# Optimization experiments

Measured on AMD Instinct MI355X. Metric: run time of the kernel, lower is better.

## Reference

```python
import math
import jax, jax.numpy as jnp
from jax import lax

D_MODEL = 1024
BATCH = 8
SEQ = 4096
DEPTH = 2

GRID_W = 64
CTX_LEN = 256
N_MOD = 6
EPS = 1e-6
ATTN_WIDTH = D_MODEL // 2
LRU_WIDTH = D_MODEL // 4
SGU_WIDTH = D_MODEL - ATTN_WIDTH - LRU_WIDTH
ATTN_HEADS = 4
ATTN_V_DIM = ATTN_WIDTH // ATTN_HEADS
ATTN_QK_DIM = ATTN_V_DIM // 2
ROPE_AXIS_DIM = ATTN_QK_DIM // 2
ROPE_THETA = 10000.0
Q_BLOCK = 128
LRU_HEADS = 4
LRU_BLOCK = LRU_WIDTH // LRU_HEADS
CONV_WIDTH = 4
CONV_PAD_L = 1
LRU_C = 8.0
SGU_GROUPS = 4
SGU_GROUP_DIM = SGU_WIDTH // SGU_GROUPS
CHUNK = 128
FFN_HIDDEN = -(-8 * D_MODEL // (3 * 256)) * 256
Q0 = 0
K0 = ATTN_WIDTH
V0 = 2 * ATTN_WIDTH
LX0 = 3 * ATTN_WIDTH
LG0 = LX0 + LRU_WIDTH
SU0 = LG0 + LRU_WIDTH
SV0 = SU0 + SGU_WIDTH
PROJ_WIDTH = SV0 + SGU_WIDTH


def rmsnorm(x, g):
    xf = x.astype(jnp.float32)
    y = xf * lax.rsqrt(jnp.mean(xf * xf, axis=-1, keepdims=True) + EPS)
    return (y * g).astype(x.dtype)


def modulate(h, shift, scale):
    return h * (1 + scale) + shift


def axial_rope_tables(t_len):
    rows = t_len // GRID_W
    row = jnp.repeat(jnp.arange(rows), GRID_W).astype(jnp.float32)
    col = jnp.tile(jnp.arange(GRID_W), rows).astype(jnp.float32)
    n = ROPE_AXIS_DIM // 2
    inv = ROPE_THETA ** (-jnp.arange(n, dtype=jnp.float32) / n)
    ang_r = row[:, None] * inv[None, :]
    ang_c = col[:, None] * inv[None, :]
    return (jnp.cos(ang_r), jnp.sin(ang_r), jnp.cos(ang_c), jnp.sin(ang_c))


def _rotate(x, cos, sin):
    n = x.shape[-1] // 2
    x1, x2 = x[..., :n], x[..., n:]
    cos = cos[None, :, None, :]
    sin = sin[None, :, None, :]
    return jnp.concatenate([x1 * cos - x2 * sin, x1 * sin + x2 * cos], axis=-1)


def apply_rope(x, tabs):
    cr, sr, cc, sc = tabs
    xr = _rotate(x[..., :ROPE_AXIS_DIM], cr, sr)
    xc = _rotate(x[..., ROPE_AXIS_DIM:], cc, sc)
    return jnp.concatenate([xr, xc], axis=-1).astype(x.dtype)


def diff_attention(q1, q2, k1, k2, v, lam):
    scale = ATTN_QK_DIM ** -0.5
    s1 = jnp.einsum('bqhd,bkhd->bhqk', q1, k1).astype(jnp.float32) * scale
    s2 = jnp.einsum('bqhd,bkhd->bhqk', q2, k2).astype(jnp.float32) * scale
    w = jax.nn.softmax(s1, axis=-1) - lam * jax.nn.softmax(s2, axis=-1)
    return jnp.einsum('bhqk,bkhe->bqhe', w.astype(v.dtype), v)


def attention_mixer(pl, pc, lam_q, lam_k, g_attn, lam_init, tabs, need_ctx):
    B, T = pl.shape[0], pl.shape[1]
    Tc = pc.shape[1]
    H2 = 2 * ATTN_HEADS
    ql = apply_rope(pl[..., Q0:K0].reshape(B, T, H2, ATTN_QK_DIM), tabs)
    kl = apply_rope(pl[..., K0:V0].reshape(B, T, H2, ATTN_QK_DIM), tabs)
    vl = pl[..., V0:LX0].reshape(B, T, ATTN_HEADS, ATTN_V_DIM)
    qc = pc[..., Q0:K0].reshape(B, Tc, H2, ATTN_QK_DIM)
    kc = pc[..., K0:V0].reshape(B, Tc, H2, ATTN_QK_DIM)
    vc = pc[..., V0:LX0].reshape(B, Tc, ATTN_HEADS, ATTN_V_DIM)
    lq = lam_q.astype(jnp.float32)
    lk = lam_k.astype(jnp.float32)
    lam = jnp.exp(jnp.sum(lq[0] * lk[0])) - jnp.exp(jnp.sum(lq[1] * lk[1])) + lam_init
    k1 = jnp.concatenate([kc[:, :, 0::2], kl[:, :, 0::2]], axis=1)
    k2 = jnp.concatenate([kc[:, :, 1::2], kl[:, :, 1::2]], axis=1)
    v = jnp.concatenate([vc, vl], axis=1)
    nb = T // Q_BLOCK
    qb = ql.reshape(B, nb, Q_BLOCK, H2, ATTN_QK_DIM).swapaxes(0, 1)
    ol = lax.map(lambda q: diff_attention(q[:, :, 0::2], q[:, :, 1::2], k1, k2, v, lam), qb)
    ol = ol.swapaxes(0, 1).reshape(B, T, ATTN_HEADS, ATTN_V_DIM)

    def post(o):
        o = rmsnorm(o, g_attn) * (1.0 - lam_init)
        return o.reshape(o.shape[0], o.shape[1], ATTN_WIDTH)

    yl = post(ol)
    yc = None
    if need_ctx:
        oc = diff_attention(qc[:, :, 0::2], qc[:, :, 1::2], kc[:, :, 0::2], kc[:, :, 1::2], vc, lam)
        yc = post(oc)
    return yl, yc


def short_conv(x, w, b):
    T = x.shape[1]
    xp = jnp.pad(x, ((0, 0), (CONV_PAD_L, CONV_WIDTH - 1 - CONV_PAD_L), (0, 0)))
    return sum(xp[:, k:k + T] * w[k] for k in range(CONV_WIDTH)) + b


def block_diag(x, w):
    B, T = x.shape[0], x.shape[1]
    xh = x.reshape(B, T, LRU_HEADS, LRU_BLOCK)
    return jnp.einsum('bthi,hij->bthj', xh, w).reshape(B, T, LRU_WIDTH)


def _combine(e1, e2):
    a1, b1 = e1
    a2, b2 = e2
    return a1 * a2, a2 * b1 + b2


def linear_scan(a, bt, h0, reverse):
    idx = -1 if reverse else 0
    bt = bt.at[:, idx].add(a[:, idx] * h0)
    _, h = lax.associative_scan(_combine, (a, bt), reverse=reverse, axis=1)
    return h


def rglru_direction(xc, w_a, b_a, w_x, b_x, lam, h0, reverse):
    xf = xc.astype(jnp.float32)
    r = jax.nn.sigmoid(block_diag(xf, w_a) + b_a)
    i = jax.nn.sigmoid(block_diag(xf, w_x) + b_x)
    log_a = -LRU_C * r * jax.nn.softplus(-lam)
    a = jnp.exp(log_a)
    bt = jnp.sqrt(jnp.maximum(-jnp.expm1(2.0 * log_a), 0.0)) * (i * xf)
    h = linear_scan(a, bt, h0, reverse)
    final = h[:, 0] if reverse else h[:, -1]
    return h, final


def rglru_mixer(pl, pc, conv_w, conv_b, w_a, b_a, w_x, b_x, lam, need_ctx):
    cl = short_conv(pl[..., LX0:LG0], conv_w, conv_b)
    cc = short_conv(pc[..., LX0:LG0], conv_w, conv_b)
    B = pl.shape[0]
    h0 = jnp.zeros((B, LRU_WIDTH), jnp.float32)
    hl_sum = 0
    hc_sum = 0
    for d, rev in enumerate((False, True)):
        h_c, s_c = rglru_direction(cc, w_a[d], b_a[d], w_x[d], b_x[d], lam[d], h0, rev)
        h_l, _ = rglru_direction(cl, w_a[d], b_a[d], w_x[d], b_x[d], lam[d], s_c, rev)
        hl_sum = hl_sum + h_l
        hc_sum = hc_sum + h_c
    yl = hl_sum.astype(pl.dtype) * jax.nn.gelu(pl[..., LG0:SU0])
    yc = hc_sum.astype(pc.dtype) * jax.nn.gelu(pc[..., LG0:SU0]) if need_ctx else None
    return yl, yc


def sgu_mixer(p, g, w_s, b_s):
    B, T = p.shape[0], p.shape[1]
    u = jax.nn.gelu(p[..., SU0:SV0])
    v = jax.nn.gelu(p[..., SV0:PROJ_WIDTH])
    vn = rmsnorm(v.reshape(B, T, SGU_GROUPS, SGU_GROUP_DIM), g.reshape(SGU_GROUPS, SGU_GROUP_DIM))
    vc = vn.reshape(B, T // CHUNK, CHUNK, SGU_GROUPS, SGU_GROUP_DIM)
    m = jnp.einsum('gpq,bnqgc->bnpgc', w_s, vc) + b_s.T[:, :, None]
    return u * m.reshape(B, T, SGU_WIDTH)


def swiglu(h, wg, wu, wd):
    return (jax.nn.silu(h @ wg) * (h @ wu)) @ wd


def setup_inputs(seed: int = 0) -> dict:
    key = jax.random.key(seed)
    ks = jax.random.split(key, 28)
    f32 = jnp.float32
    L = DEPTH

    def nrm(k, shape, s):
        return jax.random.normal(k, shape, f32) * s

    u = jax.random.uniform(ks[16], (L, 2, LRU_WIDTH), f32, 0.9, 0.999)
    sig = u ** (1.0 / LRU_C)
    lru_lambda = jnp.log(sig) - jnp.log1p(-sig)
    return {
        'x': nrm(ks[0], (BATCH, SEQ, D_MODEL), 1.0),
        'c': nrm(ks[1], (BATCH, D_MODEL), 1.0),
        'ctx': nrm(ks[2], (BATCH, CTX_LEN, D_MODEL), 1.0),
        'c_ctx': nrm(ks[3], (D_MODEL,), 1.0),
        'w_ada': nrm(ks[4], (L, D_MODEL, N_MOD * D_MODEL), 0.5 * D_MODEL ** -0.5),
        'b_ada': nrm(ks[5], (L, N_MOD * D_MODEL), 0.02),
        'g_norm1': 1.0 + nrm(ks[6], (L, D_MODEL), 0.02),
        'g_norm2': 1.0 + nrm(ks[7], (L, D_MODEL), 0.02),
        'w_in': nrm(ks[8], (L, D_MODEL, PROJ_WIDTH), D_MODEL ** -0.5),
        'lam_q': nrm(ks[9], (L, 2, ATTN_QK_DIM), 0.1),
        'lam_k': nrm(ks[10], (L, 2, ATTN_QK_DIM), 0.1),
        'g_attn': 1.0 + nrm(ks[11], (L, ATTN_V_DIM), 0.02),
        'conv_w': nrm(ks[12], (L, CONV_WIDTH, LRU_WIDTH), CONV_WIDTH ** -0.5),
        'conv_b': nrm(ks[13], (L, LRU_WIDTH), 0.02),
        'w_rg_a': nrm(ks[14], (L, 2, LRU_HEADS, LRU_BLOCK, LRU_BLOCK), LRU_BLOCK ** -0.5),
        'b_rg_a': nrm(ks[15], (L, 2, LRU_WIDTH), 0.02),
        'w_rg_x': nrm(ks[17], (L, 2, LRU_HEADS, LRU_BLOCK, LRU_BLOCK), LRU_BLOCK ** -0.5),
        'b_rg_x': nrm(ks[18], (L, 2, LRU_WIDTH), 0.02),
        'lru_lambda': lru_lambda,
        'g_sgu': 1.0 + nrm(ks[19], (L, SGU_WIDTH), 0.02),
        'w_spatial': nrm(ks[20], (L, SGU_GROUPS, CHUNK, CHUNK), CHUNK ** -0.5),
        'b_spatial': 1.0 + nrm(ks[21], (L, SGU_GROUPS, CHUNK), 0.02),
        'w_out': nrm(ks[22], (L, D_MODEL, D_MODEL), D_MODEL ** -0.5),
        'w_ffn_gate': nrm(ks[23], (L, D_MODEL, FFN_HIDDEN), D_MODEL ** -0.5),
        'w_ffn_up': nrm(ks[24], (L, D_MODEL, FFN_HIDDEN), D_MODEL ** -0.5),
        'w_ffn_down': nrm(ks[25], (L, FFN_HIDDEN, D_MODEL), FFN_HIDDEN ** -0.5),
        'g_final': 1.0 + nrm(ks[26], (D_MODEL,), 0.02),
    }


def reference(x, c, ctx, c_ctx, w_ada, b_ada, g_norm1, g_norm2, w_in, lam_q, lam_k, g_attn,
              conv_w, conv_b, w_rg_a, b_rg_a, w_rg_x, b_rg_x, lru_lambda, g_sgu, w_spatial,
              b_spatial, w_out, w_ffn_gate, w_ffn_up, w_ffn_down, g_final):
    S = x.shape[1]
    tabs = axial_rope_tables(S)
    xl, xc = x, ctx
    for l in range(DEPTH):
        last = l == DEPTH - 1
        lam_init = 0.8 - 0.6 * math.exp(-0.3 * l)
        mod_l = jnp.split((jax.nn.silu(c) @ w_ada[l] + b_ada[l])[:, None, :], N_MOD, axis=-1)
        mod_c = jnp.split(jax.nn.silu(c_ctx) @ w_ada[l] + b_ada[l], N_MOD, axis=-1)
        hl = modulate(rmsnorm(xl, g_norm1[l]), mod_l[0], mod_l[1])
        hc = modulate(rmsnorm(xc, g_norm1[l]), mod_c[0], mod_c[1])
        pl = hl @ w_in[l]
        pc = hc @ w_in[l]
        al, ac = attention_mixer(pl, pc, lam_q[l], lam_k[l], g_attn[l], lam_init, tabs, not last)
        rl, rc = rglru_mixer(pl, pc, conv_w[l], conv_b[l], w_rg_a[l], b_rg_a[l], w_rg_x[l],
                             b_rg_x[l], lru_lambda[l], not last)
        sl = sgu_mixer(pl, g_sgu[l], w_spatial[l], b_spatial[l])
        xl = xl + mod_l[2] * (jnp.concatenate([al, rl, sl], axis=-1) @ w_out[l])
        hl2 = modulate(rmsnorm(xl, g_norm2[l]), mod_l[3], mod_l[4])
        xl = xl + mod_l[5] * swiglu(hl2, w_ffn_gate[l], w_ffn_up[l], w_ffn_down[l])
        if not last:
            sc = sgu_mixer(pc, g_sgu[l], w_spatial[l], b_spatial[l])
            xc = xc + mod_c[2] * (jnp.concatenate([ac, rc, sc], axis=-1) @ w_out[l])
            hc2 = modulate(rmsnorm(xc, g_norm2[l]), mod_c[3], mod_c[4])
            xc = xc + mod_c[5] * swiglu(hc2, w_ffn_gate[l], w_ffn_up[l], w_ffn_down[l])
    return rmsnorm(xl, g_final)
```

## Files before the change

kernel.hip:

```cpp
#include <hip/hip_runtime.h>
#include <hip/hip_cooperative_groups.h>
#include <cstdio>
#include <cstdint>
namespace cg = cooperative_groups;

#ifndef MK_SINGLE
#define MK_SINGLE 1
#endif
#ifndef PH_MASK
#define PH_MASK 0xFFFF
#endif
#define EN(k) (((PH_MASK) >> (k)) & 1)
#ifndef PROBE_NDUP
#define PROBE_NDUP 0
#define PROBE_DUP0 0
#define PROBE_DUPSTEP 6
#endif
#ifndef PROBE_ATTREP
#define PROBE_ATTREP 1
#endif
#ifndef ATT_VAR
#define ATT_VAR 0
#endif

// ... 259 lines not shown
                        for (int n = 0; n < 2; ++n) { f32x4 t = v[bj][n]; t.x = gelu_tanh(t.x); t.y = gelu_tanh(t.y); t.z = gelu_tanh(t.z); t.w = gelu_tanh(t.w); v[bj][n] = t; }
                }
                bf16_t* rp = P + row * PW + colb;
#pragma unroll
                for (int bj = 0; bj < 2; ++bj)
#pragma unroll
                    for (int n = 0; n < 2; ++n) { u32x2 w; w.x = cvtpk(v[bj][n].x, v[bj][n].y); w.y = cvtpk(v[bj][n].z, v[bj][n].w); *(u32x2*)(rp + bj * 128 + n * 16) = w; }
            }
        }
    }
};
struct EpiSwiGLU {
    static constexpr bool PERM = true, AFTER_DRAIN = false;
    bf16_t* H; const float* rowss; const float* sW;
    __device__ __forceinline__ void operator()(const f32x4 (&acc)[2][2][4][2], const pg8::Unit& u, int wr, int wc, int fr, int fq) const {
        const int b = u.pm / 17, j17 = u.pm - b * 17; const int ms = (j17 == 0) ? 8 : b;
        const int colb = wc * 32 + 8 * fq;
        f32x4 bg[2], bu[2];
#pragma unroll
        for (int n = 0; n < 2; ++n) { bg[n] = *(const f32x4*)(sW + ms * NF + u.pn * 256 + colb + 4 * n); bu[n] = *(const f32x4*)(sW + ms * NF + u.pn * 256 + 128 + colb + 4 * n); }
        float rstd_[2][4]; rows_rstd(rowss, u.pm, wr, fr, rstd_);
#pragma unroll
        for (int ai = 0; ai < 2; ++ai)
#pragma unroll
            for (int m = 0; m < 4; ++m) {
                const int rt = ai * 128 + wr * 64 + m * 16 + fr; const size_t row = (size_t)u.pm * 256 + rt;
                const float rstd = rstd_[ai][m];
                f32x4 hm[2];
#pragma unroll
                for (int n = 0; n < 2; ++n) { const f32x4 g = acc[ai][0][m][n] * rstd + bg[n], up = acc[ai][1][m][n] * rstd + bu[n];
                    hm[n].x = silu_f(g.x) * up.x; hm[n].y = silu_f(g.y) * up.y; hm[n].z = silu_f(g.z) * up.z; hm[n].w = silu_f(g.w) * up.w; }
                u32x4 w; w.x = cvtpk(hm[0].x, hm[0].y); w.y = cvtpk(hm[0].z, hm[0].w); w.z = cvtpk(hm[1].x, hm[1].y); w.w = cvtpk(hm[1].z, hm[1].w);
                *(u32x4*)(H + row * FH + u.pn * 128 + colb) = w;
            }
    }
};
template <int MODE> struct EpiRes {
    static constexpr bool PERM = true, AFTER_DRAIN = false;
    const float* xin_lat; const float* xin_ctx; float* xo_lat; float* xo_ctx;
    const float* gate; const float* gp; const float* scp;
    const float* gn; const float* scn; bf16_t* A; float* rowss; int write_a;
    __device__ __forceinline__ void operator()(const f32x4 (&acc)[2][2][4][2], const pg8::Unit& u, int wr, int wc, int fr, int fq) const {
        const int b = u.pm / 17, j17 = u.pm - b * 17; const bool ctx = (j17 == 0); const int ms = ctx ? 8 : b;
        const float* xi = ctx ? xin_ctx + (size_t)b * CTXL * DM : xin_lat + ((size_t)b * SEQ + (size_t)(j17 - 1) * 256) * DM;
        float* xo = ctx ? xo_ctx + (size_t)b * CTXL * DM : xo_lat + ((size_t)b * SEQ + (size_t)(j17 - 1) * 256) * DM;
        const int colb = u.pn * 256 + wc * 32 + 8 * fq;
        float ss[2][4];
#pragma unroll
        for (int ai = 0; ai < 2; ++ai)
#pragma unroll
            for (int m = 0; m < 4; ++m) ss[ai][m] = 0.f;
#pragma unroll
        for (int bj = 0; bj < 2; ++bj) {
            const int col = colb + bj * 128;
            f32x4 gv[2], fc[2], rf[2];
#pragma unroll
            for (int n = 0; n < 2; ++n) { gv[n] = *(const f32x4*)(gate + ms * NMOD + col + 4 * n);
                if (write_a) fc[n] = *(const f32x4*)(gn + col + 4 * n) * (*(const f32x4*)(scn + ms * NMOD + col + 4 * n) + 1.f); else fc[n] = (f32x4){0.f, 0.f, 0.f, 0.f};
                if (MODE == 1) { const f32x4 f = *(const f32x4*)(gp + col + 4 * n) * (*(const f32x4*)(scp + ms * NMOD + col + 4 * n) + 1.f);
                    rf[n].x = __builtin_amdgcn_rcpf(f.x); rf[n].y = __builtin_amdgcn_rcpf(f.y); rf[n].z = __builtin_amdgcn_rcpf(f.z); rf[n].w = __builtin_amdgcn_rcpf(f.w); } }
#pragma unroll
            for (int ai = 0; ai < 2; ++ai) {
                f32x4 xl[4][2];
#pragma unroll
                for (int m = 0; m < 4; ++m) { const int rt = ai * 128 + wr * 64 + m * 16 + fr;
                    if (MODE == 0) { const unsigned xo4 = ((unsigned)rt * DM + (unsigned)col) * 4u;
#pragma unroll
                        for (int n = 0; n < 2; ++n) xl[m][n] = *(const f32x4*)((const char*)xi + (xo4 + 16u * n)); }
                    else { const u32x4 w = *(const u32x4*)((const char*)A + (((unsigned)u.pm * 256u + (unsigned)rt) * DM + (unsigned)col) * 2u);
                        xl[m][0] = (f32x4){bflo(w.x), bfhi(w.x), bflo(w.y), bfhi(w.y)} * rf[0]; xl[m][1] = (f32x4){bflo(w.z), bfhi(w.z), bflo(w.w), bfhi(w.w)} * rf[1]; } }
                asm volatile("" ::: "memory");
#pragma unroll
                for (int m = 0; m < 4; ++m) {
                    const int rt = ai * 128 + wr * 64 + m * 16 + fr;
                    const unsigned xo4 = ((unsigned)rt * DM + (unsigned)col) * 4u;
                    f32x4 xv[2];
#pragma unroll
                    for (int n = 0; n < 2; ++n) { xv[n] = xl[m][n] + gv[n] * acc[ai][bj][m][n];
                        if (MODE == 1) *(f32x4*)((char*)xo + (xo4 + 16u * n)) = xv[n];
                        ss[ai][m] += (xv[n].x * xv[n].x + xv[n].y * xv[n].y) + (xv[n].z * xv[n].z + xv[n].w * xv[n].w); }
                    if (write_a) { const f32x4 a0 = xv[0] * fc[0], a1 = xv[1] * fc[1];
                        u32x4 w; w.x = cvtpk(a0.x, a0.y); w.y = cvtpk(a0.z, a0.w); w.z = cvtpk(a1.x, a1.y); w.w = cvtpk(a1.z, a1.w);
                        *(u32x4*)((char*)A + (((unsigned)u.pm * 256u + (unsigned)rt) * DM + (unsigned)col) * 2u) = w; }
                }
            }
        }
#pragma unroll
        for (int ai = 0; ai < 2; ++ai)
#pragma unroll
            for (int m = 0; m < 4; ++m) { float s = ss[ai][m]; s += __shfl_xor(s, 16); s += __shfl_xor(s, 32);
                if (fq == 0) rowss[((size_t)u.pm * 256 + ai * 128 + wr * 64 + m * 16 + fr) * 16 + u.pn * 4 + wc] = s; }
    }
};
namespace att {
using s16x4 = __attribute__((ext_vector_type(4))) short;
using f32x16 = __attribute__((ext_vector_type(16))) float;
constexpr int SHM_V = 16384, SHM_K = 8192, OFF_V = 0, OFF_K = 32768, OFF_WS = 49152, OFF_ST = 51200, LDS_TOTAL = OFF_ST + 65536;
constexpr float SCALE = 0.125f, THR = 8.f;
#define KSWZ(row, colB) ((row) * 128 + ((colB) ^ (((row) & 7) << 4)))
#define SBAR() __builtin_amdgcn_sched_barrier(0)
__device__ __forceinline__ int crow(int r, int hi) { return (r & 3) + 8 * (r >> 2) + 4 * hi; }
__device__ __forceinline__ void partialSM(f32x16& p0, f32x16& p1, float& m_reg, float& mn, float& alpha) {
  constexpr float C = SCALE * 1.4426950408889634f;
  float pmax = p0[0];
#pragma unroll
  for (int r = 1; r < 16; ++r) pmax = fmaxf(pmax, p0[r]);
#pragma unroll
  for (int r = 0; r < 16; ++r) pmax = fmaxf(pmax, p1[r]);
  { auto rr = __builtin_amdgcn_permlane32_swap(__float_as_uint(pmax), __float_as_uint(pmax), false, false);
    pmax = fmaxf(__uint_as_float(rr[0]), __uint_as_float(rr[1])); }
  if (__builtin_expect(__all(pmax - m_reg <= THR / SCALE), 1)) { mn = m_reg; alpha = 1.f; }
  else { mn = fmaxf(m_reg, pmax); alpha = __builtin_amdgcn_exp2f((m_reg - mn) * C); m_reg = mn; }
  const float mnC = -mn * C;
#pragma unroll
  for (int r = 0; r < 16; ++r) p0[r] = fmaf(p0[r], C, mnC);
#pragma unroll
  for (int r = 0; r < 16; ++r) p1[r] = fmaf(p1[r], C, mnC);
#pragma unroll
  for (int r = 0; r < 16; ++r) p0[r] = __builtin_amdgcn_exp2f(p0[r]);
}
__device__ __forceinline__ void finishSM(f32x16& p0, f32x16& p1, float alpha, float& l_reg, bf16x8& pa0, bf16x8& pa1, bf16x8& pa2, bf16x8& pa3) {
#pragma unroll
  for (int r = 0; r < 16; ++r) p1[r] = __builtin_amdgcn_exp2f(p1[r]);
  float ps = 0;
#pragma unroll
  for (int r = 0; r < 16; ++r) ps += p0[r];
#pragma unroll
  for (int r = 0; r < 16; ++r) ps += p1[r];
  { auto rr = __builtin_amdgcn_permlane32_swap(__float_as_uint(ps), __float_as_uint(ps), false, false);
    ps = __uint_as_float(rr[0]) + __uint_as_float(rr[1]); }
  l_reg = l_reg * alpha + ps;
#define PK4(P, BASE, OUT) do { unsigned a0 = cvtpk(P[BASE + 0], P[BASE + 1]), a1 = cvtpk(P[BASE + 2], P[BASE + 3]);   \
    unsigned b0 = cvtpk(P[BASE + 4], P[BASE + 5]), b1 = cvtpk(P[BASE + 6], P[BASE + 7]);                              \
    auto r0 = __builtin_amdgcn_permlane32_swap(a0, b0, false, false); auto r1 = __builtin_amdgcn_permlane32_swap(a1, b1, false, false); \
    u32x4 w = {r0[0], r1[0], r0[1], r1[1]}; OUT = *reinterpret_cast<bf16x8*>(&w); } while (0)
  PK4(p0, 0, pa0); PK4(p0, 8, pa1); PK4(p1, 0, pa2); PK4(p1, 8, pa3);
#undef PK4
}
__device__ __forceinline__ void qkt(f32x16& p0, f32x16& p1, const char* Ks, const bf16x8* qr, int r32, int hi) {
  p0 = f32x16{}; p1 = f32x16{};
#pragma unroll
  for (int d0 = 0; d0 < 4; ++d0) { const int cb = d0 * 32 + hi * 16;
    const bf16x8 b0 = *reinterpret_cast<const bf16x8*>(Ks + KSWZ(r32, cb));
    const bf16x8 b1 = *reinterpret_cast<const bf16x8*>(Ks + KSWZ(32 + r32, cb));
    p0 = __builtin_amdgcn_mfma_f32_32x32x16_bf16(b0, qr[d0], p0, 0, 0, 0);
    p1 = __builtin_amdgcn_mfma_f32_32x32x16_bf16(b1, qr[d0], p1, 0, 0, 0); }
}
__device__ __forceinline__ int v_st(int k, int c) { const int kk = (k & ~0xC) | ((k & 4) << 1) | ((k & 8) >> 1); return ((kk >> 3) * 4 + (c >> 5)) * 512 + ((kk & 7) * 32 + (c & 31)) * 2; }
__device__ __forceinline__ int v_rd_base(int lane) { return ((lane & 3) << 3) | (((lane >> 2) & 3) << 6) | (((lane >> 4) & 1) << 5) | (((lane >> 5) & 1) << 8); }
constexpr int v_rd_off(int d0, int ks, int half) { return d0 * 512 + ks * 4096 + half * 2048; }
template <int OFF> __device__ __forceinline__ s16x4 tr_read(int vb) {
  s16x4 r; asm volatile("ds_read_b64_tr_b16 %0, %1 offset:%2" : "=&v"(r) : "v"(vb), "i"(OFF) : "memory"); return r;
}
template <int D0> __device__ __forceinline__ void pv_one(f32x16& od, int vb, bf16x8 pa0, bf16x8 pa1, bf16x8 pa2, bf16x8 pa3) {
  const s16x4 l0 = tr_read<v_rd_off(D0, 0, 0)>(vb), h0 = tr_read<v_rd_off(D0, 0, 1)>(vb), l1 = tr_read<v_rd_off(D0, 1, 0)>(vb), h1 = tr_read<v_rd_off(D0, 1, 1)>(vb);
  const s16x4 l2 = tr_read<v_rd_off(D0, 2, 0)>(vb), h2 = tr_read<v_rd_off(D0, 2, 1)>(vb), l3 = tr_read<v_rd_off(D0, 3, 0)>(vb), h3 = tr_read<v_rd_off(D0, 3, 1)>(vb);
  asm volatile("s_waitcnt lgkmcnt(0)" ::: "memory"); SBAR();
#define PK(L, H) (bf16x8){L[0], L[1], L[2], L[3], H[0], H[1], H[2], H[3]}
  od = __builtin_amdgcn_mfma_f32_32x32x16_bf16(pa0, PK(l0, h0), od, 0, 0, 0);
  od = __builtin_amdgcn_mfma_f32_32x32x16_bf16(pa1, PK(l1, h1), od, 0, 0, 0);
  od = __builtin_amdgcn_mfma_f32_32x32x16_bf16(pa2, PK(l2, h2), od, 0, 0, 0);
  od = __builtin_amdgcn_mfma_f32_32x32x16_bf16(pa3, PK(l3, h3), od, 0, 0, 0);
#undef PK
}
__device__ __forceinline__ void pv_d0(f32x16* o, int vb, bf16x8 pa0, bf16x8 pa1, bf16x8 pa2, bf16x8 pa3) {
  pv_one<0>(o[0], vb, pa0, pa1, pa2, pa3); pv_one<1>(o[1], vb, pa0, pa1, pa2, pa3); pv_one<2>(o[2], vb, pa0, pa1, pa2, pa3); pv_one<3>(o[3], vb, pa0, pa1, pa2, pa3);
}
__device__ __forceinline__ void attn_unit(char* lds, const bf16_t* __restrict__ P, bf16_t* __restrict__ Y, int b, int h, int qb, float lam, const float* __restrict__ gattn, float oscale) {
  int tid_ = threadIdx.x; asm volatile("" : "+v"(tid_));
  const int tid = tid_, wid = tid >> 6, lane = tid & 63, r32 = lane & 31, hi = lane >> 5;
  const unsigned rowb = (unsigned)b * TB, q0 = rowb + (unsigned)qb * 256;
  const int seq = (qb == 0) ? CTXL : TB, NT = seq / 64;
  char* V_lds = lds + OFF_V; char* K_lds = lds + OFF_K;
  float* ws = (float*)(lds + OFF_WS) + wid * 64; float* li_l = ws; float* al_l = ws + 32;
  unsigned* stash = (unsigned*)(lds + OFF_ST) + wid * 2048;
  const int sr = tid >> 4, sc = (tid & 15) * 8, vst0 = v_st(sr, sc), vst1 = v_st(32 + sr, sc);
  const int kr = tid >> 3, kc = (tid & 7) * 8, kst = KSWZ(kr, kc * 2);
  const int vb0 = (int)(uintptr_t)V_lds + v_rd_base(lane);
  const char* Pc = (const char*)P;
  const unsigned voff = ((rowb + sr) * PW + V0c + h * 128 + sc) * 2u;
#pragma unroll 1
  for (int map = 0; map < 2; ++map) {
    const unsigned qoff = ((q0 + wid * 32 + r32) * PW + Q0c + h * 128 + map * 64 + hi * 8) * 2u;
    const unsigned koff = ((rowb + kr) * PW + K0c + h * 128 + map * 64 + kc) * 2u;
    bf16x8 qr[4];
#pragma unroll
    for (int d0 = 0; d0 < 4; ++d0) qr[d0] = *reinterpret_cast<const bf16x8*>(Pc + (qoff + d0 * 32));
    float m_reg = -1e30f, l_reg = 0; f32x16 o[4] = {};
    struct { bf16x8 vs0, vs1, ks; } sr_[1];
#define SLOAD(i, k0) do { const unsigned ko_ = (unsigned)(k0) * (PW * 2u); sr_[i].vs0 = *reinterpret_cast<const bf16x8*>(Pc + (voff + ko_)); sr_[i].vs1 = *reinterpret_cast<const bf16x8*>(Pc + (voff + ko_ + 32u * PW * 2u)); \
    sr_[i].ks = *reinterpret_cast<const bf16x8*>(Pc + (koff + ko_)); } while (0)
#define SWRITE(bf, i) do { *(bf16x8*)(V_lds + (bf) * SHM_V + vst0) = sr_[i].vs0; *(bf16x8*)(V_lds + (bf) * SHM_V + vst1) = sr_[i].vs1; \
    *(bf16x8*)(K_lds + (bf) * SHM_K + kst) = sr_[i].ks; } while (0)
#define SWAIT() asm volatile("s_waitcnt vmcnt(0)" ::: "memory")
#define RESC(a) do { if (__any((a) < 1.f)) { if (hi == 0) al_l[r32] = (a); asm volatile("s_waitcnt lgkmcnt(0)" ::: "memory"); \
    _Pragma("unroll") for (int d = 0; d < 4; ++d) _Pragma("unroll") for (int r = 0; r < 16; ++r) o[d][r] *= al_l[crow(r, hi)]; } } while (0)
    f32x16 pA0, pA1, pB0, pB1; float mnA, mnB, alA, alB; bf16x8 pa0, pa1, pa2, pa3;
    constexpr int SE = 0, SO = 0;
    SLOAD(SE, 0); asm volatile("s_waitcnt vmcnt(0)" ::: "memory"); SWRITE(0, SE); __syncthreads();
    qkt(pA0, pA1, K_lds, qr, r32, hi); partialSM(pA0, pA1, m_reg, mnA, alA);
    SLOAD(SO, 64);
    SWAIT(); SWRITE(1, SO); __syncthreads();
    for (int j = 1; j + 1 < NT; j += 2) {
      SBAR(); qkt(pB0, pB1, K_lds + SHM_K, qr, r32, hi);
      finishSM(pA0, pA1, alA, l_reg, pa0, pa1, pa2, pa3); SBAR();
      SLOAD(SO, (j + 1) * 64); SBAR();
      pv_d0(o, vb0, pa0, pa1, pa2, pa3); partialSM(pB0, pB1, m_reg, mnB, alB);
      __syncthreads(); SWAIT(); SWRITE(0, SE);
      RESC(alB); __syncthreads();
      SBAR(); qkt(pA0, pA1, K_lds, qr, r32, hi);
      finishSM(pB0, pB1, alB, l_reg, pa0, pa1, pa2, pa3); SBAR();
      SLOAD(SE, (j + 2) * 64); SBAR();
      pv_d0(o, vb0 + SHM_V, pa0, pa1, pa2, pa3); partialSM(pA0, pA1, m_reg, mnA, alA);
      __syncthreads(); SWAIT(); SWRITE(1, SO);
      RESC(alA); __syncthreads();
    }
    SBAR(); qkt(pB0, pB1, K_lds + SHM_K, qr, r32, hi);
    finishSM(pA0, pA1, alA, l_reg, pa0, pa1, pa2, pa3); SBAR();
    pv_d0(o, vb0, pa0, pa1, pa2, pa3); partialSM(pB0, pB1, m_reg, mnB, alB);
    __syncthreads(); RESC(alB);
    finishSM(pB0, pB1, alB, l_reg, pa0, pa1, pa2, pa3); SBAR();
    pv_d0(o, vb0 + SHM_V, pa0, pa1, pa2, pa3);
    if (hi == 0) li_l[r32] = l_reg; asm volatile("s_waitcnt lgkmcnt(0)" ::: "memory");
    if (map == 0) {
#pragma unroll
      for (int r = 0; r < 16; ++r) { const float rl = __builtin_amdgcn_rcpf(li_l[crow(r, hi)]);
        stash[(r * 2 + 0) * 64 + lane] = cvtpk(o[0][r] * rl, o[1][r] * rl); stash[(r * 2 + 1) * 64 + lane] = cvtpk(o[2][r] * rl, o[3][r] * rl); SBAR(); }
    } else if (ATT_VAR != 1) {
      char* Yc = (char*)Y; const unsigned yoff = ((q0 + wid * 32) * DM + h * 128 + r32) * 2u;
      float gv[4];
#pragma unroll
      for (int d0 = 0; d0 < 4; ++d0) gv[d0] = gattn[d0 * 32 + r32] * oscale;
      SBAR();
#pragma unroll
      for (int r = 0; r < 16; ++r) { const float rl = lam * __builtin_amdgcn_rcpf(li_l[crow(r, hi)]);
        const unsigned w0 = stash[(r * 2 + 0) * 64 + lane], w1 = stash[(r * 2 + 1) * 64 + lane];
        const float e0 = bflo(w0) - o[0][r] * rl, e1 = bfhi(w0) - o[1][r] * rl, e2 = bflo(w1) - o[2][r] * rl, e3 = bfhi(w1) - o[3][r] * rl;
        float ssq = (e0 * e0 + e1 * e1) + (e2 * e2 + e3 * e3);
        if (ATT_VAR != 3) { ssq += __shfl_xor(ssq, 1); ssq += __shfl_xor(ssq, 2); ssq += __shfl_xor(ssq, 4); ssq += __shfl_xor(ssq, 8); ssq += __shfl_xor(ssq, 16); }
        const float rs = rsqrtf(ssq * (1.f / 128.f) + 1e-6f);
        bf16_t* yr = (bf16_t*)(Yc + (yoff + (unsigned)crow(r, hi) * (DM * 2u)));
        if (ATT_VAR != 4) { yr[0] = f2bf(e0 * rs * gv[0]); yr[32] = f2bf(e1 * rs * gv[1]); yr[64] = f2bf(e2 * rs * gv[2]); yr[96] = f2bf(e3 * rs * gv[3]); } else { yr[0] = f2bf(e0 * rs + e1 + e2 + e3); } SBAR(); }
    }
    __syncthreads();
#undef SLOAD
#undef SWRITE
#undef SWAIT
#undef RESC
  }
}
#undef KSWZ
}
namespace lru {
using att::f32x16; using att::crow;
constexpr int RS = 528;
constexpr int OFF_CL = 0, OFF_YS = 128 * RS, OFF_CY = 2 * 128 * RS;
template <int CTRL, int RMASK> __device__ __forceinline__ float dppf(float oldv, float src) {
  return __int_as_float(__builtin_amdgcn_update_dpp(__float_as_int(oldv), __float_as_int(src), CTRL, RMASK, 0xF, false));
}
template <bool PASS2>
__device__ __forceinline__ void lru_unit(char* lds, const bf16_t* __restrict__ P, bf16_t* __restrict__ Y, int b, int c, const float* __restrict__ convw, const float* __restrict__ convb,
                                         const bf16_t* __restrict__ wrg, const float* __restrict__ ba, const float* __restrict__ bx, const float* __restrict__ c8, float* lrus) {
  int tid_ = threadIdx.x; asm volatile("" : "+v"(tid_));
  const int tid = tid_, wid = tid >> 6, lane = tid & 63, r32 = lane & 31, hi = lane >> 5;
  const unsigned R0 = (unsigned)b * TB + (unsigned)c * 128;
  const int seg_lo = (c < 2) ? 0 : CTXL, seg_hi = (c < 2) ? CTXL : TB;
  const char* Pc = (const char*)P;
  {
    const int ch8 = (tid & 31) * 8, t0 = (tid >> 5) * 8;
    u32x4 xr[11];
#pragma unroll
    for (int i = 0; i < 11; ++i) { const int tt = c * 128 + t0 - 1 + i;
      if (tt >= seg_lo && tt < seg_hi) xr[i] = *(const u32x4*)(Pc + (((unsigned)b * TB + (unsigned)tt) * PW + LX0 + ch8) * 2u); else xr[i] = (u32x4){0u, 0u, 0u, 0u}; }
    float w[4][8], bb[8];
#pragma unroll
    for (int k = 0; k < 4; ++k) { const f32x4 a = *(const f32x4*)(convw + k * 256 + ch8), d = *(const f32x4*)(convw + k * 256 + ch8 + 4);
      w[k][0] = a.x; w[k][1] = a.y; w[k][2] = a.z; w[k][3] = a.w; w[k][4] = d.x; w[k][5] = d.y; w[k][6] = d.z; w[k][7] = d.w; }
    { const f32x4 a = *(const f32x4*)(convb + ch8), d = *(const f32x4*)(convb + ch8 + 4); bb[0] = a.x; bb[1] = a.y; bb[2] = a.z; bb[3] = a.w; bb[4] = d.x; bb[5] = d.y; bb[6] = d.z; bb[7] = d.w; }
#pragma unroll
    for (int i = 0; i < 8; ++i) { float acc[8];
#pragma unroll
      for (int e = 0; e < 8; ++e) acc[e] = bb[e];
#pragma unroll
      for (int k = 0; k < 4; ++k) { const u32x4 xv = xr[i + k];
        acc[0] += bflo(xv.x) * w[k][0]; acc[1] += bfhi(xv.x) * w[k][1]; acc[2] += bflo(xv.y) * w[k][2]; acc[3] += bfhi(xv.y) * w[k][3];
        acc[4] += bflo(xv.z) * w[k][4]; acc[5] += bfhi(xv.z) * w[k][5]; acc[6] += bflo(xv.w) * w[k][6]; acc[7] += bfhi(xv.w) * w[k][7]; }
      u32x4 o; o.x = cvtpk(acc[0], acc[1]); o.y = cvtpk(acc[2], acc[3]); o.z = cvtpk(acc[4], acc[5]); o.w = cvtpk(acc[6], acc[7]);
      *(u32x4*)(lds + OFF_CL + (t0 + i) * RS + ch8 * 2) = o; }
  }
  if (PASS2) {
    const int d = tid >> 8, ch = tid & 255;
    const int np = d ? (c < 2 ? 1 - c : NCHUNK + 1 - c) : c;
    float cy = 0.f;
    const float* sb = lrus + ((size_t)b * NCHUNK * 4 + (size_t)d * 2) * 256 + ch;
    if (np > 0) { float A[NCHUNK], H[NCHUNK];
#pragma unroll
      for (int i = 0; i < NCHUNK; ++i) { int p = i < np ? i : np - 1;
        const int u = d ? (c < 2 ? 1 - p : (p == 0 ? 1 : (p == 1 ? 0 : NCHUNK + 1 - p))) : p;
        A[i] = sb[(size_t)u * 1024]; H[i] = sb[(size_t)u * 1024 + 256]; }
#pragma unroll
      for (int i = 0; i < NCHUNK; ++i) if (i < np) cy = A[i] * cy + H[i];
    }
    ((float*)(lds + OFF_CY))[tid] = cy;
  }
  __syncthreads();
  const int hh = wid >> 1, jh = wid & 1, chb = hh * 64 + jh * 32;
#pragma unroll 1
  for (int d = 0; d < 2; ++d) {
    const bf16_t* wa = wrg + ((0 * 2 + d) * 4 + hh) * 4096 + (jh * 32 + r32) * 64 + hi * 8;
    const bf16_t* wx = wrg + ((1 * 2 + d) * 4 + hh) * 4096 + (jh * 32 + r32) * 64 + hi * 8;
    bf16x8 fa[4], fx[4];
#pragma unroll
    for (int k = 0; k < 4; ++k) { fa[k] = *reinterpret_cast<const bf16x8*>(wa + k * 16); fx[k] = *reinterpret_cast<const bf16x8*>(wx + k * 16); }
    float carry[16], Pc_[16], bav[16], bxv[16], c8v[16];
#pragma unroll
    for (int q = 0; q < 4; ++q) { const int co = d * 256 + chb + 8 * q + 4 * hi;
      const f32x4 b4 = *(const f32x4*)(ba + co), x4 = *(const f32x4*)(bx + co), c4 = *(const f32x4*)(c8 + co);
      bav[4 * q] = b4.x; bav[4 * q + 1] = b4.y; bav[4 * q + 2] = b4.z; bav[4 * q + 3] = b4.w; bxv[4 * q] = x4.x; bxv[4 * q + 1] = x4.y; bxv[4 * q + 2] = x4.z; bxv[4 * q + 3] = x4.w;
      c8v[4 * q] = c4.x; c8v[4 * q + 1] = c4.y; c8v[4 * q + 2] = c4.z; c8v[4 * q + 3] = c4.w; }
#pragma unroll
    for (int r = 0; r < 16; ++r) { carry[r] = 0.f; Pc_[r] = 1.f; }
    if (PASS2) { const float* cyp = (const float*)(lds + OFF_CY) + d * 256 + chb + 4 * hi;
#pragma unroll
      for (int q = 0; q < 4; ++q) { const f32x4 v = *(const f32x4*)(cyp + 8 * q); carry[4 * q] = v.x; carry[4 * q + 1] = v.y; carry[4 * q + 2] = v.z; carry[4 * q + 3] = v.w; } }
    const int tokl = d ? 31 - r32 : r32;
#pragma unroll 1
    for (int ti = 0; ti < 4; ++ti) {
      const int tt = d ? 3 - ti : ti;
      char* rowp = lds + OFF_CL + (tt * 32 + tokl) * RS;
      f32x16 za = {}, zx = {};
#pragma unroll
      for (int k = 0; k < 4; ++k) { const bf16x8 xb = *reinterpret_cast<const bf16x8*>(rowp + (hh * 64 + k * 16 + hi * 8) * 2);
        za = __builtin_amdgcn_mfma_f32_32x32x16_bf16(fa[k], xb, za, 0, 0, 0); zx = __builtin_amdgcn_mfma_f32_32x32x16_bf16(fx[k], xb, zx, 0, 0, 0); }
      float av[16], bv[16];
#pragma unroll
      for (int q = 0; q < 4; ++q) { const u32x2 cw = *(const u32x2*)(rowp + (chb + 8 * q + 4 * hi) * 2);
        const float clv[4] = {bflo(cw.x), bfhi(cw.x), bflo(cw.y), bfhi(cw.y)};
#pragma unroll
        for (int i = 0; i < 4; ++i) { const int r = 4 * q + i;
          const float rg = sigm(za[r] + bav[r]), ig = sigm(zx[r] + bxv[r]);
          const float a = fexp(-c8v[r] * rg);
          av[r] = a; bv[r] = __builtin_amdgcn_sqrtf(fmaxf(1.f - a * a, 0.f)) * ig * clv[i]; } }
#define LRU_SCAN(CTRL, RM) _Pragma("unroll") for (int r = 0; r < 16; ++r) { const float ap = dppf<CTRL, RM>(1.f, av[r]), bp = dppf<CTRL, RM>(0.f, bv[r]); bv[r] = av[r] * bp + bv[r]; av[r] = av[r] * ap; }
      LRU_SCAN(0x111, 0xF) LRU_SCAN(0x112, 0xF) LRU_SCAN(0x114, 0xF) LRU_SCAN(0x118, 0xF) LRU_SCAN(0x142, 0xA)
#undef LRU_SCAN
#pragma unroll
      for (int q = 0; q < 4; ++q) { float hv[4];
#pragma unroll
        for (int i = 0; i < 4; ++i) { const int r = 4 * q + i; hv[i] = bv[r] + av[r] * carry[r];
          carry[r] = __shfl(hv[i], 31, 32);
          if (!PASS2) Pc_[r] *= __shfl(av[r], 31, 32); }
        if (PASS2) { u32x2* yp = (u32x2*)(lds + OFF_YS + (tt * 32 + tokl) * RS + (chb + 8 * q + 4 * hi) * 2);
          if (d) { const u32x2 o = *yp; hv[0] += bflo(o.x); hv[1] += bfhi(o.x); hv[2] += bflo(o.y); hv[3] += bfhi(o.y); }
          u32x2 w; w.x = cvtpk(hv[0], hv[1]); w.y = cvtpk(hv[2], hv[3]); *yp = w; } }
    }
    if (!PASS2) { if (r32 == 0) { float* sb = lrus + ((((size_t)b * NCHUNK + c) * 2 + d) * 2) * 256 + chb + 4 * hi;
#pragma unroll
        for (int q = 0; q < 4; ++q) { *(f32x4*)(sb + 8 * q) = (f32x4){Pc_[4 * q], Pc_[4 * q + 1], Pc_[4 * q + 2], Pc_[4 * q + 3]};
          *(f32x4*)(sb + 256 + 8 * q) = (f32x4){carry[4 * q], carry[4 * q + 1], carry[4 * q + 2], carry[4 * q + 3]}; } } }
  }
  if (PASS2) {
    __syncthreads();
    const int ch8 = (tid & 31) * 8;
#pragma unroll
    for (int i = 0; i < 8; ++i) { const int t = (tid >> 5) + 16 * i;
      const u32x4 hv = *(const u32x4*)(lds + OFF_YS + t * RS + ch8 * 2), gv = *(const u32x4*)(Pc + ((R0 + t) * PW + LG0 + ch8) * 2u);
      u32x4 o; o.x = cvtpk(bflo(hv.x) * bflo(gv.x), bfhi(hv.x) * bfhi(gv.x)); o.y = cvtpk(bflo(hv.y) * bflo(gv.y), bfhi(hv.y) * bfhi(gv.y));
      o.z = cvtpk(bflo(hv.z) * bflo(gv.z), bfhi(hv.z) * bfhi(gv.z)); o.w = cvtpk(bflo(hv.w) * bflo(gv.w), bfhi(hv.w) * bfhi(gv.w));
      *(u32x4*)((char*)Y + ((R0 + t) * DM + 512 + ch8) * 2u) = o; }
  }
  __syncthreads();
}
}

namespace sgu {
using att::f32x16; using att::crow;
constexpr int VS = 272;
__device__ __forceinline__ void sgu_unit(char* lds, const bf16_t* __restrict__ P, bf16_t* __restrict__ Y, int b, int c, const bf16_t* __restrict__ wsp, const float* __restrict__ gsgu, const float* __restrict__ bsp) {
  int tid_ = threadIdx.x; asm volatile("" : "+v"(tid_));
  const int tid = tid_, wid = tid >> 6, lane = tid & 63, r32 = lane & 31, hi = lane >> 5;
  const size_t R0 = (size_t)b * TB + (size_t)c * 128;
  { const int q = tid & 127, g = tid >> 7;
    const bf16_t* vp = P + (R0 + q) * PW + SV0 + g * 64;
    u32x4 xv[8]; float ss = 0.f;
#pragma unroll
    for (int i = 0; i < 8; ++i) { xv[i] = *(const u32x4*)(vp + i * 8);
      const float a0 = bflo(xv[i].x), a1 = bfhi(xv[i].x), a2 = bflo(xv[i].y), a3 = bfhi(xv[i].y), a4 = bflo(xv[i].z), a5 = bfhi(xv[i].z), a6 = bflo(xv[i].w), a7 = bfhi(xv[i].w);
      ss += (a0 * a0 + a1 * a1) + (a2 * a2 + a3 * a3) + (a4 * a4 + a5 * a5) + (a6 * a6 + a7 * a7); }
    const float rs = rsqrtf(ss * (1.f / 64.f) + 1e-6f);
    char* dst = lds + (g * 64) * VS + q * 2;
#pragma unroll
    for (int i = 0; i < 8; ++i) { const float* gp = gsgu + g * 64 + i * 8; const f32x4 g0 = *(const f32x4*)gp, g1 = *(const f32x4*)(gp + 4);
      *(bf16_t*)(dst + (i * 8 + 0) * VS) = f2bf(bflo(xv[i].x) * rs * g0.x); *(bf16_t*)(dst + (i * 8 + 1) * VS) = f2bf(bfhi(xv[i].x) * rs * g0.y);
      *(bf16_t*)(dst + (i * 8 + 2) * VS) = f2bf(bflo(xv[i].y) * rs * g0.z); *(bf16_t*)(dst + (i * 8 + 3) * VS) = f2bf(bfhi(xv[i].y) * rs * g0.w);
      *(bf16_t*)(dst + (i * 8 + 4) * VS) = f2bf(bflo(xv[i].z) * rs * g1.x); *(bf16_t*)(dst + (i * 8 + 5) * VS) = f2bf(bfhi(xv[i].z) * rs * g1.y);
      *(bf16_t*)(dst + (i * 8 + 6) * VS) = f2bf(bflo(xv[i].w) * rs * g1.z); *(bf16_t*)(dst + (i * 8 + 7) * VS) = f2bf(bfhi(xv[i].w) * rs * g1.w); }
  }
  __syncthreads();
  { const int gg = wid >> 1, chalf = wid & 1, cc = gg * 64 + chalf * 32 + r32;
    bf16x8 vb[8];
#pragma unroll
    for (int k = 0; k < 8; ++k) vb[k] = *reinterpret_cast<const bf16x8*>(lds + cc * VS + (k * 16 + hi * 8) * 2);
#pragma unroll 1
    for (int pt = 0; pt < 4; ++pt) { f32x16 acc = {};
      const bf16_t* ap = wsp + (gg * 128 + pt * 32 + r32) * 128 + hi * 8;
#pragma unroll
      for (int k = 0; k < 8; ++k) { const bf16x8 A = *reinterpret_cast<const bf16x8*>(ap + k * 16); acc = __builtin_amdgcn_mfma_f32_32x32x16_bf16(A, vb[k], acc, 0, 0, 0); }
#pragma unroll
      for (int r = 0; r < 16; ++r) { const int p = pt * 32 + crow(r, hi); const float m = acc[r] + bsp[gg * 128 + p];
        const float uu = bf2f(P[(R0 + p) * PW + SU0 + cc]); Y[(R0 + p) * DM + 768 + cc] = f2bf(uu * m); } }
  }
  __syncthreads();
}
}
__device__ __forceinline__ unsigned pk2(float lo, float hi) { return cvtpk(lo, hi); }
__device__ __forceinline__ void transpose_item(const float* __restrict__ W, int K, int N, bf16_t* __restrict__ WT, int row_base, LAS float* scr, int kb, int nb, int lane) {
    const int k0 = 64 * kb, n0 = 32 * nb;
#pragma unroll 8
    for (int i = 0; i < 32; ++i) { const int kk = 2 * i + (lane >> 5); scr[kk * 33 + (lane & 31)] = W[(size_t)(k0 + kk) * N + n0 + (lane & 31)]; }
    asm volatile("s_waitcnt lgkmcnt(0)" ::: "memory");
    const int c = lane & 7;
#pragma unroll
    for (int j = 0; j < 4; ++j) { const int n = (lane >> 3) + 8 * j; const LAS float* s = scr + (8 * c) * 33 + n;
        u32x4 o; o.x = pk2(s[0 * 33], s[1 * 33]); o.y = pk2(s[2 * 33], s[3 * 33]); o.z = pk2(s[4 * 33], s[5 * 33]); o.w = pk2(s[6 * 33], s[7 * 33]);
        *(u32x4*)(WT + (size_t)(row_base + n) * K + k0 + 8 * c) = o; }
    asm volatile("s_waitcnt lgkmcnt(0)" ::: "memory");
}
__device__ __forceinline__ void gemv_item(const LAS float* a_lds, LAS float* red, const float* __restrict__ W, int N, int n0, float* __restrict__ out, int ldo, int obase, const float* __restrict__ bias) {
    const int tid = threadIdx.x, wid = tid >> 6, lane = tid & 63, c4 = (lane & 15) * 4, ks = lane >> 4;
    f32x4 acc[NMS];
#pragma unroll
    for (int ms = 0; ms < NMS; ++ms) acc[ms] = (f32x4){0.f, 0.f, 0.f, 0.f};
    const float* wp = W + (size_t)(wid * 128 + ks) * N + n0 + c4;
#pragma unroll 8
    for (int st = 0; st < 32; ++st) { const f32x4 wv = *(const f32x4*)(wp + (size_t)st * 4 * N); const int k = wid * 128 + st * 4 + ks;
#pragma unroll
        for (int ms = 0; ms < NMS; ++ms) acc[ms] += wv * a_lds[ms * 1024 + k]; }
#pragma unroll
    for (int ms = 0; ms < NMS; ++ms) {
        f32x4 v = acc[ms];
        v.x += __shfl_xor(v.x, 16); v.y += __shfl_xor(v.y, 16); v.z += __shfl_xor(v.z, 16); v.w += __shfl_xor(v.w, 16);
        v.x += __shfl_xor(v.x, 32); v.y += __shfl_xor(v.y, 32); v.z += __shfl_xor(v.z, 32); v.w += __shfl_xor(v.w, 32);
        if (ks == 0) { LAS float* rp = red + (wid * NMS + ms) * 64 + c4; rp[0] = v.x; rp[1] = v.y; rp[2] = v.z; rp[3] = v.w; }
    }
    __syncthreads();
    for (int i = tid; i < NMS * 64; i += 512) { const int ms = i >> 6, c = i & 63; float s = 0.f;
#pragma unroll
        for (int w = 0; w < 8; ++w) s += red[(w * NMS + ms) * 64 + c];
        if (bias) s += bias[n0 + c];
        out[(size_t)ms * ldo + obase + c] = s; }
    __syncthreads();
}
__device__ __forceinline__ float wave_sum(float v) {
#pragma unroll
    for (int o = 1; o < 64; o <<= 1) v += __shfl_xor(v, o);
    return v;
}

#define XB_TMO      128
#define XB_XCNT(j)  (256  + 64 * (j))
#define XB_XSUB(j)  (1280 + 64 * (j))
#define XB_XGEN(j)  (2304 + 64 * (j))
#define XB_TOP      3328
#define XB_TOPGEN   3392
#define XCD_BAR_WORDS 3456
#define XB_SPIN_CAP (1u << 18)

__device__ __forceinline__ unsigned xb_ld(unsigned* p)              { return __hip_atomic_load(p, __ATOMIC_RELAXED, __HIP_MEMORY_SCOPE_AGENT); }
__device__ __forceinline__ unsigned xb_add(unsigned* p, unsigned v) { return __hip_atomic_fetch_add(p, v, __ATOMIC_RELAXED, __HIP_MEMORY_SCOPE_AGENT); }
__device__ __forceinline__ unsigned xb_xcc_id() { return (unsigned)__builtin_amdgcn_s_getreg((3 << 11) | 20) & 0xFu; }
#define XB_SPIN(cond, bar) do { unsigned _sp = 0; while (cond) { __builtin_amdgcn_s_sleep(1); \
    if ((++_sp & 255u) == 0u) { if (xb_ld(&(bar)[XB_TMO])) break; if (_sp > XB_SPIN_CAP) { atomicAdd(&(bar)[XB_TMO], 1u); break; } } } } while (0)

struct XcdBarrier {
    unsigned* bar; unsigned x;
    volatile LAS unsigned* st;
};

__device__ __forceinline__ XcdBarrier xcd_barrier_post(unsigned* bar, volatile LAS unsigned* st) {
    XcdBarrier b; b.bar = bar; b.x = xb_xcc_id(); b.st = st;
    if (threadIdx.x == 0) (void)xb_add(&bar[XB_XCNT(b.x)], 1u);
    return b;
}
__device__ __forceinline__ void xcd_barrier_complete(unsigned* bar, unsigned x, unsigned& nloc, unsigned& nx) {
    const unsigned G = gridDim.x * gridDim.y * gridDim.z;
    unsigned sum, cnt, mine, sp = 0u;
    for (;;) {
        sum = 0u; cnt = 0u; mine = 0u;
#pragma unroll
        for (unsigned j = 0; j < 16; ++j) { const unsigned c = xb_ld(&bar[XB_XCNT(j)]); sum += c; cnt += (c > 0u) ? 1u : 0u; mine = (j == x) ? c : mine; }
        if (sum == G) break;
        __builtin_amdgcn_s_sleep(1);
        if ((++sp & 255u) == 0u) { if (xb_ld(&bar[XB_TMO])) break; if (sp > XB_SPIN_CAP) { atomicAdd(&bar[XB_TMO], 1u); break; } }
    }
    nloc = mine > 0u ? mine : 1u; nx = cnt > 0u ? cnt : 1u;
}

__device__ __forceinline__ void xcd_barrier(const XcdBarrier& b) {
    asm volatile("s_waitcnt vmcnt(0)" ::: "memory");
    __syncthreads();
    if (threadIdx.x == 0) {
        unsigned* bar = b.bar;
        __builtin_amdgcn_s_waitcnt(0);
        unsigned nloc = b.st[0], nx = b.st[1];
        if (nloc == 0u) { xcd_barrier_complete(bar, b.x, nloc, nx); b.st[0] = nloc; b.st[1] = nx; }
        const unsigned old = xb_add(&bar[XB_XSUB(b.x)], 1u);
        const unsigned gen = old / nloc;
        if (old + 1u == (gen + 1u) * nloc) {
            __builtin_amdgcn_fence(__ATOMIC_RELEASE, "agent");
            asm volatile("s_waitcnt vmcnt(0)" ::: "memory");
            const unsigned og = xb_add(&bar[XB_TOP], 1u);
            const unsigned tg = og / nx;
            if (og + 1u == (tg + 1u) * nx) xb_add(&bar[XB_TOPGEN], 1u);
            else XB_SPIN(xb_ld(&bar[XB_TOPGEN]) == tg, bar);
            __builtin_amdgcn_fence(__ATOMIC_ACQUIRE, "agent");
            xb_add(&bar[XB_XGEN(b.x)], 1u);
            asm volatile("s_waitcnt vmcnt(0)" ::: "memory");
        } else {
            XB_SPIN(xb_ld(&bar[XB_XGEN(b.x)]) == gen, bar);
            __builtin_amdgcn_fence(__ATOMIC_ACQUIRE, "agent");
            asm volatile("s_waitcnt vmcnt(0)" ::: "memory");
        }
    }
    __syncthreads();
}
typedef __attribute__((address_space(1))) unsigned char g_u8;
__device__ __forceinline__ unsigned char* lau(unsigned char* p) { asm volatile("" : "+s"(p)); return (unsigned char*)(g_u8*)p; }
constexpr int NPHASE = 15;
constexpr int LDS_BYTES = 147456;
struct Args { const float* in[27]; float* out; unsigned char* ws; int ph_lo, ph_hi; };
__global__ void __launch_bounds__(512, 2) hybrid_fwd(Args args) {
    extern __shared__ __attribute__((aligned(16))) unsigned char lds_raw[];
    char* lds = (char*)lds_raw;
    LAS unsigned char* ldsl = (LAS unsigned char*)lds_raw;
    const int tid = threadIdx.x, wave = __builtin_amdgcn_readfirstlane(tid >> 6);
#define LANE_LOCAL int lane_ = threadIdx.x; asm volatile("" : "+v"(lane_)); const int lane = lane_ & 63;
    const int G = gridDim.x, bx = blockIdx.x, vcu = (G % 8 == 0) ? (bx % 8) * (G / 8) + bx / 8 : bx;
    unsigned char* ws = args.ws;
    const float* const* in = args.in;
#define mods ((float*)(ws + WS_MODS))
#define shwin ((float*)(ws + WS_SHWIN))
#define shwf ((float*)(ws + WS_SHWF))
#define ropeC ((float*)(ws + WS_ROPE))
#define ropeS ((float*)(ws + WS_ROPE + 4096))
#define c8 ((float*)(ws + WS_C8))
#define lamv ((float*)(ws + WS_LAM))
#define rowss ((float*)(ws + WS_ROWSS))
#define lrus ((float*)(ws + WS_LRUS))
#define xc ((float*)(ws + WS_XC))
#define AP ((bf16_t*)(ws + WS_AP))
#define Pb ((bf16_t*)(ws + WS_P))
#define Yb ((bf16_t*)(ws + WS_Y))
#define HM ((bf16_t*)(ws + WS_HMID))
#define WSP ((bf16_t*)(ws + WS_WSP))
#define WRG ((bf16_t*)(ws + WS_WRG))
    const int lo = args.ph_lo, hi_ = args.ph_hi;
    volatile LAS unsigned* MISC = (volatile LAS unsigned*)(ldsl + LDS_BYTES - 64);
    if (tid < 16) MISC[tid] = 0u;
    __syncthreads();
    XcdBarrier bar; bar.bar = (unsigned*)(ws + WS_CTL); bar.x = 0; bar.st = nullptr;
    if (hi_ - lo > 1) bar = xcd_barrier_post((unsigned*)(ws + WS_CTL), MISC);
#define IN(k) (lo <= (k) && (k) < hi_)
#define SEAM(k) do { if (IN(k) && IN((k) + 1)) { if ((k) == 0) cg::this_grid().sync(); else xcd_barrier(bar); } } while (0)
// ... 160 lines not shown
```

Baseline: 3.382 ms.

## Prefetch SGU weights and gate operands; reorder attention PV loop by k-slice

The spatial-gating unit now loads all spatial weight fragments into registers before the normalisation phase. It also double-buffers the u-gate values and bias for the next 32-row tile while the current tile's MFMAs run, and uses 32-bit byte-offset addressing. This hides global-load latency that previously sat between MFMA chains. Separately, the attention PV step is regrouped so each k-slice feeds all four output accumulators, which changes the LDS transpose-read and barrier pattern. Holding 32 weight fragments in registers raises VGPR pressure and may reduce occupancy.

After: 3.355 ms. About the same (-0.8%).

```diff
diff --git a/kernel.hip b/kernel.hip
--- a/kernel.hip
+++ b/kernel.hip
@@ -435,19 +435,19 @@
 template <int OFF> __device__ __forceinline__ s16x4 tr_read(int vb) {
   s16x4 r; asm volatile("ds_read_b64_tr_b16 %0, %1 offset:%2" : "=&v"(r) : "v"(vb), "i"(OFF) : "memory"); return r;
 }
-template <int D0> __device__ __forceinline__ void pv_one(f32x16& od, int vb, bf16x8 pa0, bf16x8 pa1, bf16x8 pa2, bf16x8 pa3) {
-  const s16x4 l0 = tr_read<v_rd_off(D0, 0, 0)>(vb), h0 = tr_read<v_rd_off(D0, 0, 1)>(vb), l1 = tr_read<v_rd_off(D0, 1, 0)>(vb), h1 = tr_read<v_rd_off(D0, 1, 1)>(vb);
-  const s16x4 l2 = tr_read<v_rd_off(D0, 2, 0)>(vb), h2 = tr_read<v_rd_off(D0, 2, 1)>(vb), l3 = tr_read<v_rd_off(D0, 3, 0)>(vb), h3 = tr_read<v_rd_off(D0, 3, 1)>(vb);
+template <int KS> __device__ __forceinline__ void pv_ks(f32x16* o, int vb, bf16x8 pa) {
+  const s16x4 l0 = tr_read<v_rd_off(0, KS, 0)>(vb), h0 = tr_read<v_rd_off(0, KS, 1)>(vb), l1 = tr_read<v_rd_off(1, KS, 0)>(vb), h1 = tr_read<v_rd_off(1, KS, 1)>(vb);
+  const s16x4 l2 = tr_read<v_rd_off(2, KS, 0)>(vb), h2 = tr_read<v_rd_off(2, KS, 1)>(vb), l3 = tr_read<v_rd_off(3, KS, 0)>(vb), h3 = tr_read<v_rd_off(3, KS, 1)>(vb);
   asm volatile("s_waitcnt lgkmcnt(0)" ::: "memory"); SBAR();
 #define PK(L, H) (bf16x8){L[0], L[1], L[2], L[3], H[0], H[1], H[2], H[3]}
-  od = __builtin_amdgcn_mfma_f32_32x32x16_bf16(pa0, PK(l0, h0), od, 0, 0, 0);
-  od = __builtin_amdgcn_mfma_f32_32x32x16_bf16(pa1, PK(l1, h1), od, 0, 0, 0);
-  od = __builtin_amdgcn_mfma_f32_32x32x16_bf16(pa2, PK(l2, h2), od, 0, 0, 0);
-  od = __builtin_amdgcn_mfma_f32_32x32x16_bf16(pa3, PK(l3, h3), od, 0, 0, 0);
+  o[0] = __builtin_amdgcn_mfma_f32_32x32x16_bf16(pa, PK(l0, h0), o[0], 0, 0, 0);
+  o[1] = __builtin_amdgcn_mfma_f32_32x32x16_bf16(pa, PK(l1, h1), o[1], 0, 0, 0);
+  o[2] = __builtin_amdgcn_mfma_f32_32x32x16_bf16(pa, PK(l2, h2), o[2], 0, 0, 0);
+  o[3] = __builtin_amdgcn_mfma_f32_32x32x16_bf16(pa, PK(l3, h3), o[3], 0, 0, 0);
 #undef PK
 }
 __device__ __forceinline__ void pv_d0(f32x16* o, int vb, bf16x8 pa0, bf16x8 pa1, bf16x8 pa2, bf16x8 pa3) {
-  pv_one<0>(o[0], vb, pa0, pa1, pa2, pa3); pv_one<1>(o[1], vb, pa0, pa1, pa2, pa3); pv_one<2>(o[2], vb, pa0, pa1, pa2, pa3); pv_one<3>(o[3], vb, pa0, pa1, pa2, pa3);
+  pv_ks<0>(o, vb, pa0); pv_ks<1>(o, vb, pa1); pv_ks<2>(o, vb, pa2); pv_ks<3>(o, vb, pa3);
 }
 __device__ __forceinline__ void attn_unit(char* lds, const bf16_t* __restrict__ P, bf16_t* __restrict__ Y, int b, int h, int qb, float lam, const float* __restrict__ gattn, float oscale) {
   int tid_ = threadIdx.x; asm volatile("" : "+v"(tid_));
@@ -662,12 +662,22 @@
 __device__ __forceinline__ void sgu_unit(char* lds, const bf16_t* __restrict__ P, bf16_t* __restrict__ Y, int b, int c, const bf16_t* __restrict__ wsp, const float* __restrict__ gsgu, const float* __restrict__ bsp) {
   int tid_ = threadIdx.x; asm volatile("" : "+v"(tid_));
   const int tid = tid_, wid = tid >> 6, lane = tid & 63, r32 = lane & 31, hi = lane >> 5;
-  const size_t R0 = (size_t)b * TB + (size_t)c * 128;
+  const unsigned R0 = (unsigned)b * TB + (unsigned)c * 128;
+  const char* Pc = (const char*)P;
+  const int gg = wid >> 1, chalf = wid & 1, cc = gg * 64 + chalf * 32 + r32;
+  bf16x8 Af[4][8];
+  u32x4 xv[8];
   { const int q = tid & 127, g = tid >> 7;
-    const bf16_t* vp = P + (R0 + q) * PW + SV0 + g * 64;
-    u32x4 xv[8]; float ss = 0.f;
-#pragma unroll
-    for (int i = 0; i < 8; ++i) { xv[i] = *(const u32x4*)(vp + i * 8);
+    const char* vp = Pc + ((R0 + q) * PW + SV0 + g * 64) * 2u;
+#pragma unroll
+    for (int i = 0; i < 8; ++i) xv[i] = *(const u32x4*)(vp + i * 16); }
+#pragma unroll
+  for (int pt = 0; pt < 4; ++pt) { const bf16_t* ap = wsp + (gg * 128 + pt * 32 + r32) * 128 + hi * 8;
+#pragma unroll
+    for (int k = 0; k < 8; ++k) Af[pt][k] = *reinterpret_cast<const bf16x8*>(ap + k * 16); }
+  { const int q = tid & 127, g = tid >> 7; float ss = 0.f;
+#pragma unroll
+    for (int i = 0; i < 8; ++i) {
       const float a0 = bflo(xv[i].x), a1 = bfhi(xv[i].x), a2 = bflo(xv[i].y), a3 = bfhi(xv[i].y), a4 = bflo(xv[i].z), a5 = bfhi(xv[i].z), a6 = bflo(xv[i].w), a7 = bfhi(xv[i].w);
       ss += (a0 * a0 + a1 * a1) + (a2 * a2 + a3 * a3) + (a4 * a4 + a5 * a5) + (a6 * a6 + a7 * a7); }
     const float rs = rsqrtf(ss * (1.f / 64.f) + 1e-6f);
@@ -680,18 +690,22 @@
       *(bf16_t*)(dst + (i * 8 + 6) * VS) = f2bf(bflo(xv[i].w) * rs * g1.z); *(bf16_t*)(dst + (i * 8 + 7) * VS) = f2bf(bfhi(xv[i].w) * rs * g1.w); }
   }
   __syncthreads();
-  { const int gg = wid >> 1, chalf = wid & 1, cc = gg * 64 + chalf * 32 + r32;
-    bf16x8 vb[8];
+  { bf16x8 vb[8];
 #pragma unroll
     for (int k = 0; k < 8; ++k) vb[k] = *reinterpret_cast<const bf16x8*>(lds + cc * VS + (k * 16 + hi * 8) * 2);
-#pragma unroll 1
+    unsigned short uu[2][16]; f32x4 bsv[2][4];
+#define SGU_LD(pt_, s_) do { _Pragma("unroll") for (int r = 0; r < 16; ++r) uu[s_][r] = *(const unsigned short*)(Pc + ((R0 + (pt_) * 32 + crow(r, hi)) * PW + SU0 + cc) * 2u); \
+      _Pragma("unroll") for (int q4 = 0; q4 < 4; ++q4) bsv[s_][q4] = *(const f32x4*)(bsp + gg * 128 + (pt_) * 32 + 8 * q4 + 4 * hi); } while (0)
+    SGU_LD(0, 0);
+#pragma unroll
     for (int pt = 0; pt < 4; ++pt) { f32x16 acc = {};
-      const bf16_t* ap = wsp + (gg * 128 + pt * 32 + r32) * 128 + hi * 8;
-#pragma unroll
-      for (int k = 0; k < 8; ++k) { const bf16x8 A = *reinterpret_cast<const bf16x8*>(ap + k * 16); acc = __builtin_amdgcn_mfma_f32_32x32x16_bf16(A, vb[k], acc, 0, 0, 0); }
-#pragma unroll
-      for (int r = 0; r < 16; ++r) { const int p = pt * 32 + crow(r, hi); const float m = acc[r] + bsp[gg * 128 + p];
-        const float uu = bf2f(P[(R0 + p) * PW + SU0 + cc]); Y[(R0 + p) * DM + 768 + cc] = f2bf(uu * m); } }
+      if (pt + 1 < 4) SGU_LD(pt + 1, (pt + 1) & 1);
+#pragma unroll
+      for (int k = 0; k < 8; ++k) acc = __builtin_amdgcn_mfma_f32_32x32x16_bf16(Af[pt][k], vb[k], acc, 0, 0, 0);
+#pragma unroll
+      for (int r = 0; r < 16; ++r) { const int p = pt * 32 + crow(r, hi); const float m = acc[r] + bsv[pt & 1][r >> 2][r & 3];
+        *(bf16_t*)((char*)Y + ((R0 + p) * DM + 768 + cc) * 2u) = f2bf(bf2f(uu[pt & 1][r]) * m); } }
+#undef SGU_LD
   }
   __syncthreads();
 }
```
